# Kernel tuning notes

Measured on AMD Instinct MI355X. Metric: run time of the kernel, lower is better.

The kernel has to match this reference:

```python
import math
import jax, jax.numpy as jnp
from jax import lax
import numpy as np

D_MODEL = 1024
BATCH = 1
SEQ = 16384
DEPTH = 4
DEC_BATCH = 8
DEC_SEQ = 2048

GRID_W = 64
HEAD_DIM = 64
A_HEADS = 4
A_KV_HEADS = 2
B_HEADS = 4
B_KV_HEADS = 2
WINDOW = 128
BAND_BLOCK = 128
C_HEADS = 4
C_NOPE = 64
C_ROPE = 32
C_V = 64
C_Q_LORA = 384
C_KV_LORA = 256
D_HEADS = 4
D_HEAD_DIM = 32
N_BRANCH = 4
BRANCH_W = 256
D_FF = 2816
Q_BLOCK = 128
ROPE_THETA = 10000.0
EPS = 1e-6
NEG_BIG = -1e30
PROJ_SIZES = (A_HEADS * HEAD_DIM, A_KV_HEADS * HEAD_DIM, A_KV_HEADS * HEAD_DIM,
              B_HEADS * HEAD_DIM, B_KV_HEADS * HEAD_DIM, B_KV_HEADS * HEAD_DIM,
              C_Q_LORA, C_KV_LORA, C_ROPE,
              2 * D_HEADS * D_HEAD_DIM, 2 * D_HEADS * D_HEAD_DIM, 2 * D_HEADS * D_HEAD_DIM,
              N_BRANCH * D_MODEL)
PROJ_COLS = sum(PROJ_SIZES)


def rms_norm(x, g):
    xf = x.astype(jnp.float32)
    y = xf * lax.rsqrt(jnp.mean(xf * xf, axis=-1, keepdims=True) + EPS)
    return (y * g.astype(jnp.float32)).astype(x.dtype)


def rope_cos_sin(pos, dim):
    inv = 1.0 / (ROPE_THETA ** (jnp.arange(0, dim, 2, dtype=jnp.float32) / dim))
    ang = pos[:, None] * inv[None, :]
    ang = jnp.concatenate([ang, ang], axis=-1)
    return jnp.cos(ang), jnp.sin(ang)


def rotate_half(x):
    x1, x2 = jnp.split(x, 2, axis=-1)
    return jnp.concatenate([-x2, x1], axis=-1)


def apply_rope(x, cos, sin):
    c = cos[:, None, :].astype(x.dtype)
    s = sin[:, None, :].astype(x.dtype)
    return x * c + rotate_half(x) * s


def axial_rope(x, row_cs, col_cs):
    half = x.shape[-1] // 2
    return jnp.concatenate([apply_rope(x[..., :half], *row_cs),
                            apply_rope(x[..., half:], *col_cs)], axis=-1)


def sweep_query_blocks(fn, q):
    b, s = q.shape[0], q.shape[1]
    nb = s // Q_BLOCK
    qb = jnp.moveaxis(q.reshape((b, nb, Q_BLOCK) + q.shape[2:]), 1, 0)
    out = jnp.moveaxis(lax.map(fn, qb), 0, 1)
    return out.reshape((b, s) + out.shape[3:])


def dense_gqa(q, k, v, scale):
    def block(qb):
        s = jnp.einsum('bqhgd,bkhd->bhgqk', qb, k).astype(jnp.float32) * scale
        p = jax.nn.softmax(s, axis=-1).astype(v.dtype)
        return jnp.einsum('bhgqk,bkhd->bqhgd', p, v)
    return sweep_query_blocks(block, q)


def banded_sink_gqa(q, k, v, sink, scale):
    b, s, hkv, g, d = q.shape
    nb = s // BAND_BLOCK
    qb = q.reshape(b, nb, BAND_BLOCK, hkv, g, d)
    pad = ((0, 0), (BAND_BLOCK, BAND_BLOCK), (0, 0), (0, 0))
    kp = jnp.pad(k, pad).reshape(b, nb + 2, BAND_BLOCK, hkv, d)
    vp = jnp.pad(v, pad).reshape(b, nb + 2, BAND_BLOCK, hkv, v.shape[-1])
    kw = jnp.concatenate([kp[:, :-2], kp[:, 1:-1], kp[:, 2:]], axis=2)
    vw = jnp.concatenate([vp[:, :-2], vp[:, 1:-1], vp[:, 2:]], axis=2)
    sc = jnp.einsum('bnqhgd,bnkhd->bnhgqk', qb, kw).astype(jnp.float32) * scale
    qpos = jnp.arange(BAND_BLOCK)[:, None]
    kpos = jnp.arange(3 * BAND_BLOCK)[None, :] - BAND_BLOCK
    in_window = jnp.abs(kpos - qpos) <= WINDOW
    abs_k = jnp.arange(nb)[:, None] * BAND_BLOCK + kpos
    in_range = (abs_k >= 0) & (abs_k < s)
    valid = in_window[None, :, :] & in_range[:, None, :]
    sc = jnp.where(valid[None, :, None, None, :, :], sc, NEG_BIG)
    sink_col = jnp.broadcast_to(sink.reshape(hkv, g)[None, None, :, :, None, None].astype(jnp.float32),
                                sc.shape[:-1] + (1,))
    p = jax.nn.softmax(jnp.concatenate([sc, sink_col], axis=-1), axis=-1)[..., :-1]
    o = jnp.einsum('bnhgqk,bnkhd->bnqhgd', p.astype(v.dtype), vw)
    return o.reshape(b, s, hkv, g, v.shape[-1])


def differential_attention(q, k, v, lam, scale):
    def block(qb):
        sc = jnp.einsum('bqhcd,bkhcd->bhcqk', qb, k).astype(jnp.float32) * scale
        p = jax.nn.softmax(sc, axis=-1)
        a = (p[:, :, 0] - lam * p[:, :, 1]).astype(v.dtype)
        return jnp.einsum('bhqk,bkhd->bqhd', a, v)
    return sweep_query_blocks(block, q)


def swiglu(x, wi, wo):
    gate, up = jnp.split(x @ wi, 2, axis=-1)
    return (jax.nn.silu(gate) * up) @ wo


def token_mixing(xn, w_in, a_qk_g, b_sink, c_q_g, c_kv_g, c_w_uq, c_w_ukv,
                 d_lam, d_sub_g, w_branch, w_out, lambda_init, ropes):
    row_cs, col_cs, rope64, rope32 = ropes
    b, s, _ = xn.shape
    proj = xn @ w_in
    offs = np.cumsum(PROJ_SIZES)[:-1].tolist()
    (aq, ak, av, bq, bk, bv, cq, ckv, ckpe, dq, dk, dv, gl) = jnp.split(proj, offs, axis=-1)

    aq = axial_rope(rms_norm(aq.reshape(b, s, A_HEADS, HEAD_DIM), a_qk_g[0]), row_cs, col_cs)
    ak = axial_rope(rms_norm(ak.reshape(b, s, A_KV_HEADS, HEAD_DIM), a_qk_g[1]), row_cs, col_cs)
    av = av.reshape(b, s, A_KV_HEADS, HEAD_DIM)
    oa = dense_gqa(aq.reshape(b, s, A_KV_HEADS, A_HEADS // A_KV_HEADS, HEAD_DIM), ak, av,
                   HEAD_DIM ** -0.5)

    bq = apply_rope(bq.reshape(b, s, B_HEADS, HEAD_DIM), *rope64)
    bk = apply_rope(bk.reshape(b, s, B_KV_HEADS, HEAD_DIM), *rope64)
    bv = bv.reshape(b, s, B_KV_HEADS, HEAD_DIM)
    ob = banded_sink_gqa(bq.reshape(b, s, B_KV_HEADS, B_HEADS // B_KV_HEADS, HEAD_DIM), bk, bv,
                         b_sink, HEAD_DIM ** -0.5)

    cqh = (rms_norm(cq, c_q_g) @ c_w_uq).reshape(b, s, C_HEADS, C_NOPE + C_ROPE)
    q_nope, q_pe = cqh[..., :C_NOPE], apply_rope(cqh[..., C_NOPE:], *rope32)
    kvh = (rms_norm(ckv, c_kv_g) @ c_w_ukv).reshape(b, s, C_HEADS, C_NOPE + C_V)
    k_nope, cv = kvh[..., :C_NOPE], kvh[..., C_NOPE:]
    k_pe = apply_rope(ckpe.reshape(b, s, 1, C_ROPE), *rope32)
    cq_full = jnp.concatenate([q_nope, q_pe], axis=-1)
    ck_full = jnp.concatenate([k_nope, jnp.broadcast_to(k_pe, (b, s, C_HEADS, C_ROPE))], axis=-1)
    oc = dense_gqa(cq_full[:, :, :, None, :], ck_full, cv, (C_NOPE + C_ROPE) ** -0.5)

    dq = apply_rope(dq.reshape(b, s, 2 * D_HEADS, D_HEAD_DIM), *rope32).reshape(b, s, D_HEADS, 2, D_HEAD_DIM)
    dk = apply_rope(dk.reshape(b, s, 2 * D_HEADS, D_HEAD_DIM), *rope32).reshape(b, s, D_HEADS, 2, D_HEAD_DIM)
    dv = dv.reshape(b, s, D_HEADS, 2 * D_HEAD_DIM)
    lf = d_lam.astype(jnp.float32)
    lam = jnp.exp(jnp.sum(lf[0] * lf[1])) - jnp.exp(jnp.sum(lf[2] * lf[3])) + lambda_init
    od = differential_attention(dq, dk, dv, lam, D_HEAD_DIM ** -0.5)
    od = rms_norm(od, d_sub_g) * (1.0 - lambda_init)

    branches = jnp.stack([oa.reshape(b, s, BRANCH_W), ob.reshape(b, s, BRANCH_W),
                          oc.reshape(b, s, BRANCH_W), od.reshape(b, s, BRANCH_W)], axis=2)
    gates = jax.nn.sigmoid(gl.reshape(b, s, N_BRANCH, D_MODEL))
    merged = jnp.sum(gates * jnp.einsum('bsnc,ncd->bsnd', branches, w_branch), axis=2)
    return merged @ w_out


def run_trunk(x, norm_g, w_in, a_qk_norm, b_sink, c_q_norm, c_kv_norm, c_w_uq, c_w_ukv,
              d_lambda, d_subln, w_branch, w_out, ffn_wi, ffn_wo):
    s = x.shape[1]
    rows = s // GRID_W
    row = jnp.repeat(jnp.arange(rows, dtype=jnp.float32), GRID_W)
    col = jnp.tile(jnp.arange(GRID_W, dtype=jnp.float32), rows)
    pos = jnp.arange(s, dtype=jnp.float32)
    ropes = (rope_cos_sin(row, HEAD_DIM // 2), rope_cos_sin(col, HEAD_DIM // 2),
             rope_cos_sin(pos, HEAD_DIM), rope_cos_sin(pos, C_ROPE))
    for l in range(DEPTH):
        g = norm_g[l]
        lambda_init = 0.8 - 0.6 * math.exp(-0.3 * l)
        x = x + 0.5 * rms_norm(swiglu(rms_norm(x, g[0]), ffn_wi[l, 0], ffn_wo[l, 0]), g[1])
        mix = token_mixing(rms_norm(x, g[2]), w_in[l], a_qk_norm[l], b_sink[l], c_q_norm[l],
                           c_kv_norm[l], c_w_uq[l], c_w_ukv[l], d_lambda[l], d_subln[l],
                           w_branch[l], w_out[l], lambda_init, ropes)
        x = x + rms_norm(mix, g[3])
        x = x + 0.5 * rms_norm(swiglu(rms_norm(x, g[4]), ffn_wi[l, 1], ffn_wo[l, 1]), g[5])
    return x


def setup_inputs(seed: int = 0) -> dict:
    key = jax.random.key(seed)
    ks = jax.random.split(key, 17)
    f32 = jnp.float32
    nrm = lambda k, shp, sc: jax.random.normal(k, shp, f32) * sc
    return {
        "x_prompt": nrm(ks[0], (BATCH, SEQ, D_MODEL), 1.0),
        "x_sample": nrm(ks[1], (DEC_BATCH, DEC_SEQ, D_MODEL), 1.0),
        "norm_g": 1.0 + nrm(ks[2], (DEPTH, 6, D_MODEL), 0.05),
        "w_in": nrm(ks[3], (DEPTH, D_MODEL, PROJ_COLS), D_MODEL ** -0.5),
        "a_qk_norm": 1.0 + nrm(ks[4], (DEPTH, 2, HEAD_DIM), 0.05),
        "b_sink": nrm(ks[5], (DEPTH, B_HEADS), 0.5),
        "c_q_norm": 1.0 + nrm(ks[6], (DEPTH, C_Q_LORA), 0.05),
        "c_kv_norm": 1.0 + nrm(ks[7], (DEPTH, C_KV_LORA), 0.05),
        "c_w_uq": nrm(ks[8], (DEPTH, C_Q_LORA, C_HEADS * (C_NOPE + C_ROPE)), C_Q_LORA ** -0.5),
        "c_w_ukv": nrm(ks[9], (DEPTH, C_KV_LORA, C_HEADS * (C_NOPE + C_V)), C_KV_LORA ** -0.5),
        "d_lambda": nrm(ks[10], (DEPTH, 4, D_HEAD_DIM), 0.1),
        "d_subln": 1.0 + nrm(ks[11], (DEPTH, 2 * D_HEAD_DIM), 0.05),
        "w_branch": nrm(ks[12], (DEPTH, N_BRANCH, BRANCH_W, D_MODEL), BRANCH_W ** -0.5),
        "w_out": nrm(ks[13], (DEPTH, D_MODEL, D_MODEL), D_MODEL ** -0.5),
        "ffn_wi": nrm(ks[14], (DEPTH, 2, D_MODEL, 2 * D_FF), D_MODEL ** -0.5),
        "ffn_wo": nrm(ks[15], (DEPTH, 2, D_FF, D_MODEL), D_FF ** -0.5),
    }


def reference(x_prompt, x_sample, norm_g, w_in, a_qk_norm, b_sink, c_q_norm, c_kv_norm,
              c_w_uq, c_w_ukv, d_lambda, d_subln, w_branch, w_out, ffn_wi, ffn_wo):
    y_prompt = run_trunk(x_prompt, norm_g, w_in, a_qk_norm, b_sink, c_q_norm, c_kv_norm,
                         c_w_uq, c_w_ukv, d_lambda, d_subln, w_branch, w_out, ffn_wi, ffn_wo)
    y_sample = run_trunk(x_sample, norm_g, w_in, a_qk_norm, b_sink, c_q_norm, c_kv_norm,
                         c_w_uq, c_w_ukv, d_lambda, d_subln, w_branch, w_out, ffn_wi, ffn_wo)
    return (y_prompt, y_sample)
```

## Files before the change

### kernel.hip

```cpp
#include <hip/hip_runtime.h>
#include <hip/hip_cooperative_groups.h>
#include <cstdio>
#include <cstdint>
#include <type_traits>
namespace cg = cooperative_groups;

#ifndef MULTI_LAUNCH
#define MULTI_LAUNCH 0
#endif

#define DI __device__ __forceinline__
typedef unsigned short u16;
typedef __attribute__((ext_vector_type(8))) short bf16x8;
typedef __attribute__((ext_vector_type(16))) float f32x16;
typedef __attribute__((ext_vector_type(2))) float f32x2_t;
typedef __attribute__((ext_vector_type(2))) __bf16 bf16x2_t;

constexpr int T = 32768;
constexpr int DM = 1024;
constexpr int DFF = 2816;
constexpr int KP1 = 1088;
constexpr int KP2 = 2880;
constexpr int GP = 4160;
constexpr int YP = 1040;
// ... 20 lines not shown
constexpr size_t OFF_QKV = OFF_R2 + (size_t)T * GP * 2;
constexpr size_t OFF_SS = OFF_QKV + (size_t)T * 3456 * 2;
constexpr size_t OFF_R64 = OFF_SS + (size_t)T * 20 * 4;
constexpr size_t OFF_R32 = OFF_R64 + 16384ull * 32 * 8;
constexpr size_t OFF_DS = OFF_R32 + 16384ull * 16 * 8;
constexpr size_t OFF_BAR = OFF_DS + (size_t)T * 256 * 4;
constexpr size_t WS_NEEDED = OFF_BAR + 1024;

constexpr size_t Q_QA = 0;
constexpr size_t Q_KA = (size_t)T * 256;
constexpr size_t Q_VTA = (size_t)T * 384;
constexpr size_t Q_QB = (size_t)T * 512;
constexpr size_t Q_KB = (size_t)T * 768;
constexpr size_t Q_VTB = (size_t)T * 896;
constexpr size_t Q_CQ = (size_t)T * 1024;
constexpr size_t Q_CKV = (size_t)T * 1408;
constexpr size_t Q_QC = (size_t)T * 1664;
constexpr size_t Q_KC = (size_t)T * 2048;
constexpr size_t Q_VTC = (size_t)T * 2432;
constexpr size_t Q_QD = (size_t)T * 2688;
constexpr size_t Q_KD = (size_t)T * 2944;
constexpr size_t Q_VTD = (size_t)T * 3200;
constexpr size_t Q_MERGED = 0;
constexpr size_t Q_Y = (size_t)T * KP1;

struct Params {
  const float* x_prompt; const float* x_sample; const float* norm_g; const float* w_in;
  const float* a_qk_norm; const float* b_sink; const float* c_q_norm; const float* c_kv_norm;
  const float* c_w_uq; const float* c_w_ukv; const float* d_lambda; const float* d_subln;
  const float* w_branch; const float* w_out; const float* ffn_wi; const float* ffn_wo;
  float* out; char* ws;
  int phase_lo; int phase_hi; int coop; int pad0;
};

DI unsigned pk2(float a, float b) {
  f32x2_t v = {a, b};
  bf16x2_t r = __builtin_convertvector(v, bf16x2_t);
  return __builtin_bit_cast(unsigned, r);
}
DI u16 f2bf(float a) { return (u16)(pk2(a, 0.f) & 0xffffu); }
DI float bf2f(unsigned bits16) { return __uint_as_float(bits16 << 16); }
DI int crow(int v, int h) { return (v & 3) + 8 * (v >> 2) + 4 * h; }
DI int pos_of(int tok) { return tok < SEQ0 ? tok : ((tok - SEQ0) & (DSEQ - 1)); }
#define MFMA32(a, b, c) __builtin_amdgcn_mfma_f32_32x32x16_bf16((a), (b), (c), 0, 0, 0)

typedef __attribute__((ext_vector_type(4))) unsigned u32x4;
DI u32x4 gld16(const void* p) { u32x4 r; asm volatile("global_load_dwordx4 %0, %1, off" : "=v"(r) : "v"(p)); return r; }
DI void wait_vm0(u32x4& a) { asm volatile("s_waitcnt vmcnt(0)" : "+v"(a) :: "memory"); }
DI void wait_vm0(u32x4& a, u32x4& b) { asm volatile("s_waitcnt vmcnt(0)" : "+v"(a), "+v"(b) :: "memory"); }
DI void wait_vm0(u32x4& a, u32x4& b, u32x4& c) { asm volatile("s_waitcnt vmcnt(0)" : "+v"(a), "+v"(b), "+v"(c) :: "memory"); }
DI void wait_vm0(u32x4& a, u32x4& b, u32x4& c, u32x4& d) { asm volatile("s_waitcnt vmcnt(0)" : "+v"(a), "+v"(b), "+v"(c), "+v"(d) :: "memory"); }
DI u32x4 gld16s(unsigned voff, const void* sbase) { u32x4 r; asm volatile("global_load_dwordx4 %0, %1, %2" : "=v"(r) : "v"(voff), "s"(sbase)); return r; }
#define DEF_WAIT8(name, cnt) DI void name(u32x4& a, u32x4& b, u32x4& c, u32x4& d, u32x4& e, u32x4& f, u32x4& g, u32x4& h) { asm volatile("s_waitcnt vmcnt(" #cnt ")" : "+v"(a), "+v"(b), "+v"(c), "+v"(d), "+v"(e), "+v"(f), "+v"(g), "+v"(h) :: "memory"); }
#define DEF_WAIT6(name, cnt) DI void name(u32x4& a, u32x4& b, u32x4& c, u32x4& d, u32x4& e, u32x4& f) { asm volatile("s_waitcnt vmcnt(" #cnt ")" : "+v"(a), "+v"(b), "+v"(c), "+v"(d), "+v"(e), "+v"(f) :: "memory"); }
DEF_WAIT8(wait8_vm8, 8)
DEF_WAIT8(wait8_vm0, 0)
DEF_WAIT6(wait6_vm6, 6)
DEF_WAIT6(wait6_vm0, 0)
DI int opaque_tid() { int t = threadIdx.x; asm volatile("" : "+v"(t)); return t; }
DI float wave_sum(float v) {
#pragma unroll
  for (int m = 32; m >= 1; m >>= 1) v += __shfl_xor(v, m);
  return v;
}

DI void rope32_blk(f32x16& a, const float2* __restrict__ tab, int h) {
#pragma unroll
  for (int v = 0; v < 8; ++v) {
    float2 cs = tab[crow(v, h)];
    float x1 = a[v], x2 = a[v + 8];
    a[v] = x1 * cs.x - x2 * cs.y;
    a[v + 8] = x2 * cs.x + x1 * cs.y;
  }
}
DI void rope64_blk(f32x16& a0, f32x16& a1, const float2* __restrict__ tab, int h) {
#pragma unroll
  for (int v = 0; v < 16; ++v) {
    float2 cs = tab[crow(v, h)];
    float x1 = a0[v], x2 = a1[v];
    a0[v] = x1 * cs.x - x2 * cs.y;
    a1[v] = x2 * cs.x + x1 * cs.y;
  }
}
DI void store_rows(u16* __restrict__ base, int ld, int col0, const f32x16& a, int tok, int h) {
#pragma unroll
  for (int vq = 0; vq < 4; ++vq) {
    uint2 pk;
    pk.x = pk2(a[4 * vq], a[4 * vq + 1]);
    pk.y = pk2(a[4 * vq + 2], a[4 * vq + 3]);
    *(uint2*)(base + (size_t)tok * ld + col0 + 8 * vq + 4 * h) = pk;
  }
}
DI void store_T(u16* __restrict__ base, int row0, const f32x16& a, int tok, int h) {
  const int tp = (tok & ~12) | ((tok & 4) << 1) | ((tok & 8) >> 1);
#pragma unroll
  for (int v = 0; v < 16; ++v) base[(size_t)((row0 + crow(v, h)) >> 6) * 64 * T + (size_t)(tp >> 7) * 8192 + ((row0 + crow(v, h)) & 63) * 128 + (tp & 127)] = f2bf(a[v]);
}

enum { M_FFNUP = 0, M_Y = 1, M_PROJ = 2, M_CUQ = 3, M_CUKV = 4, M_MERGE = 5, M_GATE = 6 };

template <int MODE, int NJ>
DI void gemm_epilogue(f32x16 (&acc)[2][NJ], int fbase, int tbase, int r, int h, const Params& P, int layer) {
  char* ws = P.ws;
  u16* qkv = (u16*)(ws + OFF_QKV);
  const float2* R64 = (const float2*)(ws + OFF_R64);
  const float2* R32 = (const float2*)(ws + OFF_R32);
  float* SS = (float*)(ws + OFF_SS);
  if constexpr (MODE == M_FFNUP) {
    u16* H = (u16*)(ws + OFF_R2);
    const int hf0 = (fbase >> 6) * 32;
#pragma unroll
    for (int j = 0; j < NJ; ++j) {
      const int tok = tbase + j * 32 + r;
      f32x16 o;
#pragma unroll
      for (int v = 0; v < 16; ++v) {
        float g = acc[0][j][v], u = acc[1][j][v];
        o[v] = g * __builtin_amdgcn_rcpf(1.f + __builtin_amdgcn_exp2f(-1.4426950408889634f * g)) * u;
      }
      store_rows(H, KP2, hf0, o, tok, h);
    }
  } else if constexpr (MODE == M_Y) {
    float* Y = (float*)(qkv + Q_Y);
#pragma unroll
    for (int j = 0; j < NJ; ++j) {
      const int tok = tbase + j * 32 + r;
#pragma unroll
      for (int i = 0; i < 2; ++i)
#pragma unroll
        for (int vq = 0; vq < 4; ++vq) {
          float4 o = {acc[i][j][4 * vq], acc[i][j][4 * vq + 1], acc[i][j][4 * vq + 2], acc[i][j][4 * vq + 3]};
          *(float4*)(Y + (size_t)tok * YP + fbase + i * 32 + 8 * vq + 4 * h) = o;
        }
    }
  } else if constexpr (MODE == M_PROJ) {
    if (fbase < 384) {
      const bool isK = fbase >= 256;
      const float* g = P.a_qk_norm + layer * 128 + (isK ? 64 : 0);
      u16* dst = qkv + (isK ? Q_KA : Q_QA);
      const int ld = isK ? 128 : 256;
      const int c0 = isK ? fbase - 256 : fbase;
      float gv[2][16];
#pragma unroll
      for (int i = 0; i < 2; ++i)
#pragma unroll
        for (int v = 0; v < 16; ++v) gv[i][v] = g[i * 32 + crow(v, h)];
#pragma unroll
      for (int j = 0; j < NJ; ++j) {
        const int tok = tbase + j * 32 + r;
        const int pos = pos_of(tok);
        float ss = 0.f;
#pragma unroll
        for (int i = 0; i < 2; ++i)
#pragma unroll
          for (int v = 0; v < 16; ++v) ss += acc[i][j][v] * acc[i][j][v];
        ss += __shfl_xor(ss, 32);
        const float rs = rsqrtf(ss * (1.f / 64.f) + EPS);
#pragma unroll
        for (int i = 0; i < 2; ++i)
#pragma unroll
          for (int v = 0; v < 16; ++v) acc[i][j][v] *= rs * gv[i][v];
        rope32_blk(acc[0][j], R32 + (size_t)(pos >> 6) * 16, h);
        rope32_blk(acc[1][j], R32 + (size_t)(pos & 63) * 16, h);
        store_rows(dst, ld, c0, acc[0][j], tok, h);
        store_rows(dst, ld, c0 + 32, acc[1][j], tok, h);
      }
    } else if (fbase < 512) {
#pragma unroll
      for (int j = 0; j < NJ; ++j) {
        const int tok = tbase + j * 32 + r;
        store_T(qkv + Q_VTA, fbase - 384, acc[0][j], tok, h);
        store_T(qkv + Q_VTA, fbase - 384 + 32, acc[1][j], tok, h);
      }
    } else if (fbase < 896) {
      const bool isK = fbase >= 768;
      u16* dst = qkv + (isK ? Q_KB : Q_QB);
      const int ld = isK ? 128 : 256;
      const int c0 = isK ? fbase - 768 : fbase - 512;
#pragma unroll
      for (int j = 0; j < NJ; ++j) {
        const int tok = tbase + j * 32 + r;
        const int pos = pos_of(tok);
        rope64_blk(acc[0][j], acc[1][j], R64 + (size_t)pos * 32, h);
        store_rows(dst, ld, c0, acc[0][j], tok, h);
        store_rows(dst, ld, c0 + 32, acc[1][j], tok, h);
      }
    } else if (fbase < 1024) {
#pragma unroll
      for (int j = 0; j < NJ; ++j) {
        const int tok = tbase + j * 32 + r;
        store_T(qkv + Q_VTB, fbase - 896, acc[0][j], tok, h);
        store_T(qkv + Q_VTB, fbase - 896 + 32, acc[1][j], tok, h);
      }
    } else if (fbase < 1664) {
      const bool isKV = fbase >= 1408;
      u16* dst = qkv + (isKV ? Q_CKV : Q_CQ);
      const int ld = isKV ? 256 : 384;
      const int c0 = isKV ? fbase - 1408 : fbase - 1024;
      const int sb = (isKV ? 12 : 0) + (c0 >> 5);
#pragma unroll
      for (int j = 0; j < NJ; ++j) {
        const int tok = tbase + j * 32 + r;
#pragma unroll
        for (int i = 0; i < 2; ++i) {
          float ss = 0.f;
#pragma unroll
          for (int v = 0; v < 16; ++v) ss += acc[i][j][v] * acc[i][j][v];
          ss += __shfl_xor(ss, 32);
          if (h == 0) SS[(size_t)tok * 20 + sb + i] = ss;
          store_rows(dst, ld, c0 + i * 32, acc[i][j], tok, h);
        }
      }
    } else if (fbase < 2176) {
      const bool isK = fbase >= 1920;
      u16* dst = qkv + (isK ? Q_KD : Q_QD);
      const int c0 = isK ? fbase - 1920 : fbase - 1664;
#pragma unroll
      for (int j = 0; j < NJ; ++j) {
        const int tok = tbase + j * 32 + r;
        const int pos = pos_of(tok);
#pragma unroll
        for (int i = 0; i < 2; ++i) {
          rope32_blk(acc[i][j], R32 + (size_t)pos * 16, h);
          store_rows(dst, 256, c0 + i * 32, acc[i][j], tok, h);
        }
      }
    } else if (fbase < 2432) {
#pragma unroll
      for (int j = 0; j < NJ; ++j) {
        const int tok = tbase + j * 32 + r;
        store_T(qkv + Q_VTD, fbase - 2176, acc[0][j], tok, h);
        store_T(qkv + Q_VTD, fbase - 2176 + 32, acc[1][j], tok, h);
      }
    } else if (fbase == 2432) {
#pragma unroll
      for (int j = 0; j < NJ; ++j) {
        const int tok = tbase + j * 32 + r;
        const int pos = pos_of(tok);
        rope32_blk(acc[0][j], R32 + (size_t)pos * 16, h);
#pragma unroll
        for (int hd = 0; hd < 4; ++hd) store_rows(qkv + Q_KC, 384, hd * 96 + 64, acc[0][j], tok, h);
      }
    }
  } else if constexpr (MODE == M_GATE) {
    u16* G = (u16*)(ws + OFF_R2);
#pragma unroll
    for (int j = 0; j < NJ; ++j) {
      const int tok = tbase + j * 32 + r;
#pragma unroll
      for (int i = 0; i < 2; ++i) {
        f32x16 o;
#pragma unroll
        for (int v = 0; v < 16; ++v) o[v] = __builtin_amdgcn_rcpf(1.f + __builtin_amdgcn_exp2f(-1.4426950408889634f * acc[i][j][v]));
        store_rows(G, GP, fbase + i * 32, o, tok, h);
      }
    }
  } else if constexpr (MODE == M_CUQ) {
    if (fbase >= 384) return;
#pragma unroll
    for (int j = 0; j < NJ; ++j) {
      const int tok = tbase + j * 32 + r;
      const int pos = pos_of(tok);
      float ss = 0.f;
#pragma unroll
      for (int b = 0; b < 12; ++b) ss += SS[(size_t)tok * 20 + b];
      const float rs = rsqrtf(ss * (1.f / 384.f) + EPS);
#pragma unroll
      for (int i = 0; i < 2; ++i) {
        const int blk = (fbase >> 5) + i;
#pragma unroll
        for (int v = 0; v < 16; ++v) acc[i][j][v] *= rs;
        if (blk % 3 == 2) rope32_blk(acc[i][j], R32 + (size_t)pos * 16, h);
        store_rows(qkv + Q_QC, 384, blk * 32, acc[i][j], tok, h);
      }
    }
  } else if constexpr (MODE == M_CUKV) {
#pragma unroll
    for (int j = 0; j < NJ; ++j) {
      const int tok = tbase + j * 32 + r;
      float ss = 0.f;
#pragma unroll
      for (int b = 0; b < 8; ++b) ss += SS[(size_t)tok * 20 + 12 + b];
      const float rs = rsqrtf(ss * (1.f / 256.f) + EPS);
#pragma unroll
      for (int i = 0; i < 2; ++i) {
        const int blk = (fbase >> 5) + i;
        const int hd = blk >> 2, q = blk & 3;
#pragma unroll
        for (int v = 0; v < 16; ++v) acc[i][j][v] *= rs;
        if (q < 2) store_rows(qkv + Q_KC, 384, hd * 96 + q * 32, acc[i][j], tok, h);
        else store_T(qkv + Q_VTC, hd * 64 + (q - 2) * 32, acc[i][j], tok, h);
      }
    }
  } else if constexpr (MODE == M_MERGE) {
#pragma unroll
    for (int j = 0; j < NJ; ++j) {
      const int tok = tbase + j * 32 + r;
      store_rows(qkv + Q_MERGED, KP1, fbase, acc[0][j], tok, h);
      store_rows(qkv + Q_MERGED, KP1, fbase + 32, acc[1][j], tok, h);
    }
  }
}

template <int MODE, int NJ>
DI void gemm_tile(const u16* __restrict__ Wt, int ldw, const u16* __restrict__ X, int ldx, int K, int f0, int t0, char* smem,
                  const Params& P, int layer) {
  constexpr int XROWS = NJ * 64;
  u16* sW = (u16*)smem;
  u16* sX = sW + 2 * 256 * LSTR;
  const int tid = opaque_tid(), lane = tid & 63, wave = tid >> 6, r = lane & 31, h = lane >> 5;
  const int wf = wave & 3, wt = wave >> 2;
  f32x16 acc[2][NJ];
  f32x16 tot[2][MODE == M_MERGE ? NJ : 1];
#pragma unroll
  for (int i = 0; i < 2; ++i)
#pragma unroll
    for (int j = 0; j < NJ; ++j)
#pragma unroll
      for (int v = 0; v < 16; ++v) acc[i][j][v] = 0.f;
  if constexpr (MODE == M_MERGE) {
#pragma unroll
    for (int i = 0; i < 2; ++i)
#pragma unroll
      for (int j = 0; j < NJ; ++j)
#pragma unroll
        for (int v = 0; v < 16; ++v) tot[i][j][v] = 0.f;
  }
  const int nk = K >> 6;
  u32x4 wA[4], xA[NJ], wB[4], xB[NJ];
  const int crow_ = tid >> 3, ccol = (tid & 7) * 8;
  const unsigned voffW = (unsigned)(crow_ * ldw + ccol) * 2u, voffX = (unsigned)(crow_ * ldx + ccol) * 2u;
  const char* wbase = (const char*)(Wt + (size_t)f0 * ldw);
  const char* xbase = (const char*)(X + (size_t)t0 * ldx);
  const int fbase = f0 + wf * 64, tbase = t0 + wt * (NJ * 32);
  const int ldsW = crow_ * LSTR + ccol;

#define GEMM_GLOAD(WR, XR, kt_)                                                                                          \
  do {                                                                                                                   \
    _Pragma("unroll") for (int i = 0; i < 4; ++i) WR[i] = gld16s(voffW, wbase + ((size_t)(i * 64) * ldw + (kt_) * 64) * 2);  \
    _Pragma("unroll") for (int i = 0; i < NJ; ++i) XR[i] = gld16s(voffX, xbase + ((size_t)(i * 64) * ldx + (kt_) * 64) * 2); \
  } while (0)
#define GEMM_SSTORE(WR, XR, buf_, more_)                                                                                 \
  do {                                                                                                                   \
    if constexpr (NJ == 4) {                                                                                             \
      if constexpr (more_) wait8_vm8(WR[0], WR[1], WR[2], WR[3], XR[0], XR[1], XR[2], XR[3]);                            \
      else wait8_vm0(WR[0], WR[1], WR[2], WR[3], XR[0], XR[1], XR[2], XR[3]);                                            \
    } else {                                                                                                             \
      if constexpr (more_) wait6_vm6(WR[0], WR[1], WR[2], WR[3], XR[0], XR[1]);                                          \
      else wait6_vm0(WR[0], WR[1], WR[2], WR[3], XR[0], XR[1]);                                                          \
    }                                                                                                                    \
    _Pragma("unroll") for (int i = 0; i < 4; ++i) *(u32x4*)(sW + ((buf_) * 256 + i * 64) * LSTR + ldsW) = WR[i];         \
    _Pragma("unroll") for (int i = 0; i < NJ; ++i) *(u32x4*)(sX + ((buf_) * XROWS + i * 64) * LSTR + ldsW) = XR[i];      \
  } while (0)

  auto compute = [&](int buf, int kt) {
    const u16* aW = sW + (buf * 256 + wf * 64 + r) * LSTR + h * 8;
    const u16* aX = sX + (buf * XROWS + wt * (NJ * 32) + r) * LSTR + h * 8;
#pragma unroll
    for (int ks = 0; ks < 4; ++ks) {
      bf16x8 wfrag[2], xfrag[NJ];
#pragma unroll
      for (int i = 0; i < 2; ++i) wfrag[i] = *(const bf16x8*)(aW + i * 32 * LSTR + ks * 16);
#pragma unroll
      for (int j = 0; j < NJ; ++j) xfrag[j] = *(const bf16x8*)(aX + j * 32 * LSTR + ks * 16);
#pragma unroll
      for (int i = 0; i < 2; ++i)
#pragma unroll
        for (int j = 0; j < NJ; ++j) acc[i][j] = MFMA32(wfrag[i], xfrag[j], acc[i][j]);
    }
    if constexpr (MODE == M_MERGE) {
      if ((kt & 3) == 3) {
        const int br = kt >> 2;
        const u16* G = (const u16*)(P.ws + OFF_R2);
#pragma unroll
        for (int j = 0; j < NJ; ++j) {
          const int tok = tbase + j * 32 + r;
#pragma unroll
          for (int i = 0; i < 2; ++i)
#pragma unroll
            for (int vq = 0; vq < 4; ++vq) {
              uint2 gp = *(const uint2*)(G + (size_t)tok * GP + br * 1024 + fbase + i * 32 + 8 * vq + 4 * h);
              tot[i][j][4 * vq + 0] += bf2f(gp.x & 0xffffu) * acc[i][j][4 * vq + 0];
              tot[i][j][4 * vq + 1] += bf2f(gp.x >> 16) * acc[i][j][4 * vq + 1];
              tot[i][j][4 * vq + 2] += bf2f(gp.y & 0xffffu) * acc[i][j][4 * vq + 2];
              tot[i][j][4 * vq + 3] += bf2f(gp.y >> 16) * acc[i][j][4 * vq + 3];
              acc[i][j][4 * vq + 0] = 0.f; acc[i][j][4 * vq + 1] = 0.f;
              acc[i][j][4 * vq + 2] = 0.f; acc[i][j][4 * vq + 3] = 0.f;
            }
        }
      }
    }
  };

  GEMM_GLOAD(wA, xA, 0);
  GEMM_GLOAD(wB, xB, 1);
  GEMM_SSTORE(wA, xA, 0, true);
  __syncthreads();
  for (int kt = 0; kt < nk - 2; kt += 2) {
    GEMM_GLOAD(wA, xA, kt + 2);
    compute(0, kt);
    GEMM_SSTORE(wB, xB, 1, true);
    __syncthreads();
    GEMM_GLOAD(wB, xB, kt + 3);
    compute(1, kt + 1);
    GEMM_SSTORE(wA, xA, 0, true);
    __syncthreads();
  }
  compute(0, nk - 2);
  GEMM_SSTORE(wB, xB, 1, false);
  __syncthreads();
  compute(1, nk - 1);
  __syncthreads();
  if constexpr (MODE == M_MERGE) gemm_epilogue<MODE, NJ>(tot, fbase, tbase, r, h, P, layer);
  else gemm_epilogue<MODE, NJ>(acc, fbase, tbase, r, h, P, layer);
}

template <int MODE, int NJ>
DI void gemm_phase(const u16* Wt, int ldw, const u16* X, int ldx, int K, int nF, char* smem, const Params& P, int layer) {
  constexpr int TT = NJ * 64;
  const int nT = T / TT;
  const int ntiles = nF * nT;
  for (int idx = blockIdx.x; idx < ntiles; idx += gridDim.x) {
    const int tt_lo = idx & 15;
    const int rest = idx >> 4;
    const int ft = rest % nF;
    const int tt = (rest / nF) * 16 + tt_lo;
    gemm_tile<MODE, NJ>(Wt, ldw, X, ldx, K, ft * 256, tt * TT, smem, P, layer);
  }
}

template <int DQK, int NCOMP, bool BAND, int EPI>
DI void attn_item(const u16* __restrict__ Q, int ldq, const u16* __restrict__ Kp, int ldk, const u16* __restrict__ Vt,
                  int qtok0, int kbeg, int kend, float sc_l2, float sink_l2, float lam, float onorm,
                  const float* __restrict__ subg, u16* __restrict__ O, float* __restrict__ DS, char* smem) {
  constexpr int DC = DQK / NCOMP;
  constexpr int KS = DC / 16;
  constexpr int KEYS = (NCOMP == 1) ? 128 : 64;
  constexpr int KSTR = DQK + 8, VSTR = KEYS + 8;
  constexpr int KCH = DQK / 8, VCH = KEYS / 8;
  constexpr int NKC = KEYS * KCH / NTHR, NVC = 64 * VCH / NTHR;
  constexpr int KSLOT = KEYS * KSTR, VSLOT = 64 * VSTR;
  u16* sK = (u16*)smem;
  u16* sV = sK + 3 * KSLOT;
  const int tid = opaque_tid(), lane = tid & 63, wave = tid >> 6, r = lane & 31, h = lane >> 5;
  const int qtok = qtok0 + wave * 32 + r;

  bf16x8 qf[NCOMP][KS];
#pragma unroll
  for (int c = 0; c < NCOMP; ++c)
#pragma unroll
    for (int ks = 0; ks < KS; ++ks) qf[c][ks] = *(const bf16x8*)(Q + (size_t)qtok * ldq + c * DC + ks * 16 + 8 * h);

  f32x16 Oa[NCOMP][2];
  float m[NCOMP], l[NCOMP];
#pragma unroll
  for (int c = 0; c < NCOMP; ++c) {
#pragma unroll
    for (int d = 0; d < 2; ++d)
#pragma unroll
      for (int v = 0; v < 16; ++v) Oa[c][d][v] = 0.f;
    m[c] = BAND ? sink_l2 : -1e30f;
    l[c] = (BAND && h == 0) ? 1.f : 0.f;
  }

  const u16* kg[NKC]; int kso[NKC];
#pragma unroll
  for (int i = 0; i < NKC; ++i) {
    const int c = tid + i * NTHR;
    const int row = c / KCH, cc = c % KCH;
    kg[i] = Kp + (size_t)(kbeg + row) * ldk + cc * 8;
    kso[i] = row * KSTR + cc * 8;
  }
  const u16* vg[NVC]; int vso[NVC];
#pragma unroll
  for (int i = 0; i < NVC; ++i) {
    const int c = tid + i * NTHR;
    const int row = c / VCH, cc = c % VCH;
    vg[i] = Vt + (size_t)(kbeg >> 7) * 8192 + row * 128 + cc * 8;
    vso[i] = row * VSTR + cc * 8;
  }
  u32x4 kreg[NKC], vreg[NVC];
  auto loadK = [&](int t) {
#pragma unroll
    for (int i = 0; i < NKC; ++i) kreg[i] = gld16(kg[i] + (size_t)t * KEYS * ldk);
  };
  auto loadV = [&](int t) {
#pragma unroll
    for (int i = 0; i < NVC; ++i) vreg[i] = gld16(vg[i] + (size_t)t * 8192);
  };
  auto waitK = [&]() {
    if constexpr (NKC == 1) wait_vm0(kreg[0]);
    else if constexpr (NKC == 2) wait_vm0(kreg[0], kreg[1]);
    else wait_vm0(kreg[0], kreg[1], kreg[2]);
  };
  auto waitV = [&]() {
    if constexpr (NVC == 1) wait_vm0(vreg[0]);
    else wait_vm0(vreg[0], vreg[1]);
  };
  auto storeK = [&](int slot) {
#pragma unroll
    for (int i = 0; i < NKC; ++i) *(u32x4*)(sK + slot * KSLOT + kso[i]) = kreg[i];
  };
  auto storeV = [&](int slot) {
#pragma unroll
    for (int i = 0; i < NVC; ++i) *(u32x4*)(sV + slot * VSLOT + vso[i]) = vreg[i];
  };

  f32x16 S0[2], S1[2];
  bf16x8 pfA[2][2], pfB[2][2];
  float alpha_pend = 1.f;
  bool need_pend = false;

  auto att_S = [&](auto uu_t, f32x16 (&S)[2], int slot) {
    constexpr int UU = decltype(uu_t)::value;
    constexpr int C = (NCOMP == 2) ? UU : 0;
    const u16* base = sK + slot * KSLOT + ((NCOMP == 1 ? UU * 64 : 0) + r) * KSTR + (NCOMP == 2 ? UU * DC : 0) + 8 * h;
#pragma unroll
    for (int kb = 0; kb < 2; ++kb) {
#pragma unroll
      for (int v = 0; v < 16; ++v) S[kb][v] = 0.f;
#pragma unroll
      for (int ks = 0; ks < KS; ++ks) {
        bf16x8 kf = *(const bf16x8*)(base + kb * 32 * KSTR + ks * 16);
        S[kb] = MFMA32(kf, qf[C][ks], S[kb]);
      }
    }
  };
  auto att_PV = [&](auto uu_t, const bf16x8 (&pf)[2][2], int slot) {
    constexpr int UU = decltype(uu_t)::value;
    constexpr int C = (NCOMP == 2) ? UU : 0;
    const u16* base = sV + slot * VSLOT + r * VSTR + (NCOMP == 1 ? UU * 64 : 0) + 8 * h;
#pragma unroll
    for (int d = 0; d < 2; ++d)
#pragma unroll
      for (int kb = 0; kb < 2; ++kb)
#pragma unroll
        for (int s = 0; s < 2; ++s) {
          bf16x8 vf = *(const bf16x8*)(base + d * 32 * VSTR + kb * 32 + 16 * s);
          Oa[C][d] = MFMA32(vf, pf[kb][s], Oa[C][d]);
        }
  };
  auto att_rescale = [&](auto uu_t) {
    constexpr int UU = decltype(uu_t)::value;
    constexpr int C = (NCOMP == 2) ? UU : 0;
    if (need_pend) {
#pragma unroll
      for (int d = 0; d < 2; ++d)
#pragma unroll
        for (int v = 0; v < 16; ++v) Oa[C][d][v] *= alpha_pend;
    }
  };
  auto att_softmax = [&](auto uu_t, f32x16 (&S)[2], bf16x8 (&pf)[2][2], int kpos0) {
    constexpr int UU = decltype(uu_t)::value;
    constexpr int C = (NCOMP == 2) ? UU : 0;
    if constexpr (BAND) {
#pragma unroll
      for (int kb = 0; kb < 2; ++kb)
#pragma unroll
        for (int v = 0; v < 16; ++v) {
          const int d = kpos0 + kb * 32 + crow(v, h) - qtok;
          if (d > 128 || d < -128) S[kb][v] = -1e30f;
        }
    }
    float mx = S[0][0];
#pragma unroll
    for (int kb = 0; kb < 2; ++kb)
#pragma unroll
      for (int v = 0; v < 16; ++v) mx = fmaxf(mx, S[kb][v]);
    mx = fmaxf(mx, __shfl_xor(mx, 32));
    const float mold = m[C];
    const float mnew = fmaxf(mold, mx * sc_l2);
    need_pend = __builtin_amdgcn_ballot_w64(mnew > mold) != 0;
    alpha_pend = __builtin_amdgcn_exp2f(mold - mnew);
    m[C] = mnew;
    float rsum = 0.f;
#pragma unroll
    for (int kb = 0; kb < 2; ++kb)
#pragma unroll
      for (int v = 0; v < 16; ++v) {
        float p = __builtin_amdgcn_exp2f(__builtin_fmaf(S[kb][v], sc_l2, -mnew));
        S[kb][v] = p;
        rsum += p;
      }
    l[C] = l[C] * alpha_pend + rsum;
#pragma unroll
    for (int kb = 0; kb < 2; ++kb)
#pragma unroll
      for (int s = 0; s < 2; ++s) {
        u32x4 pk;
        pk.x = pk2(S[kb][8 * s + 0], S[kb][8 * s + 1]);
        pk.y = pk2(S[kb][8 * s + 2], S[kb][8 * s + 3]);
        pk.z = pk2(S[kb][8 * s + 4], S[kb][8 * s + 5]);
        pk.w = pk2(S[kb][8 * s + 6], S[kb][8 * s + 7]);
        pf[kb][s] = __builtin_bit_cast(bf16x8, pk);
      }
  };
  using U0 = std::integral_constant<int, 0>;
  using U1 = std::integral_constant<int, 1>;

  const int ntl = (kend - kbeg) / KEYS;
  auto step = [&](auto first_t, auto lk_t, auto lv_t, int t, int sa, int sb, int sc) {
    constexpr bool FIRST = decltype(first_t)::value, LK = decltype(lk_t)::value, LV = decltype(lv_t)::value;
    if constexpr (LK) loadK(t + 2);
    if constexpr (LV) loadV(t + 1);
    if constexpr (!FIRST) att_rescale(U1{});
    att_S(U1{}, S1, sa);
    if constexpr (!FIRST) att_PV(U1{}, pfB, sc);
    att_softmax(U0{}, S0, pfA, kbeg + t * KEYS);
    att_rescale(U0{});
    if constexpr (LV) att_S(U0{}, S0, sb);
    att_PV(U0{}, pfA, sa);
    att_softmax(U1{}, S1, pfB, kbeg + t * KEYS + 64);
    if constexpr (LK) { waitK(); storeK(sc); }
    if constexpr (LV) { waitV(); storeV(sb); }
    __syncthreads();
  };
  using TT = std::true_type;
  using FF = std::false_type;

  loadK(0); loadV(0);
  waitK(); waitV();
  storeK(0); storeV(0);
  loadK(1);
  waitK();
  storeK(1);
  __syncthreads();
  att_S(U0{}, S0, 0);
  int sa = 0, sb = 1, sc = 2;
  step(TT{}, TT{}, TT{}, 0, sa, sb, sc);
  { int tmp = sa; sa = sb; sb = sc; sc = tmp; }
  for (int t = 1; t < ntl - 2; ++t) {
    step(FF{}, TT{}, TT{}, t, sa, sb, sc);
    int tmp = sa; sa = sb; sb = sc; sc = tmp;
  }
  step(FF{}, FF{}, TT{}, ntl - 2, sa, sb, sc);
  { int tmp = sa; sa = sb; sb = sc; sc = tmp; }
  step(FF{}, FF{}, FF{}, ntl - 1, sa, sb, sc);
  att_rescale(U1{});
  att_PV(U1{}, pfB, sa);

  float inv[NCOMP];
#pragma unroll
  for (int c = 0; c < NCOMP; ++c) {
    float lt = l[c] + __shfl_xor(l[c], 32);
    inv[c] = 1.f / lt;
  }
  if constexpr (EPI == 1) {
#pragma unroll
    for (int d = 0; d < 2; ++d)
#pragma unroll
      for (int vq = 0; vq < 4; ++vq) {
        float4 o = {Oa[0][d][4 * vq] * inv[0], Oa[0][d][4 * vq + 1] * inv[0], Oa[0][d][4 * vq + 2] * inv[0], Oa[0][d][4 * vq + 3] * inv[0]};
        *(float4*)(DS + (size_t)qtok * 256 + d * 32 + 8 * vq + 4 * h) = o;
      }
  } else {
    if constexpr (EPI == 2) {
      float ss = 0.f;
#pragma unroll
      for (int d = 0; d < 2; ++d)
#pragma unroll
        for (int vq = 0; vq < 4; ++vq) {
          const float4 o1 = *(const float4*)(DS + (size_t)qtok * 256 + d * 32 + 8 * vq + 4 * h);
          const float a0 = o1.x - lam * Oa[0][d][4 * vq] * inv[0];
          const float a1 = o1.y - lam * Oa[0][d][4 * vq + 1] * inv[0];
          const float a2 = o1.z - lam * Oa[0][d][4 * vq + 2] * inv[0];
          const float a3 = o1.w - lam * Oa[0][d][4 * vq + 3] * inv[0];
          Oa[0][d][4 * vq] = a0; Oa[0][d][4 * vq + 1] = a1; Oa[0][d][4 * vq + 2] = a2; Oa[0][d][4 * vq + 3] = a3;
          ss += a0 * a0 + a1 * a1 + a2 * a2 + a3 * a3;
        }
      ss += __shfl_xor(ss, 32);
      const float rs = rsqrtf(ss * (1.f / 64.f) + EPS) * onorm;
#pragma unroll
      for (int d = 0; d < 2; ++d)
#pragma unroll
        for (int v = 0; v < 16; ++v) Oa[0][d][v] *= rs * subg[d * 32 + crow(v, h)];
    } else {
#pragma unroll
      for (int d = 0; d < 2; ++d)
#pragma unroll
        for (int v = 0; v < 16; ++v) Oa[0][d][v] *= inv[0];
    }
    store_rows(O, KP1, 0, Oa[0][0], qtok, h);
    store_rows(O, KP1, 32, Oa[0][1], qtok, h);
  }
  __syncthreads();
}

DI void attn_phase(const Params& P, int layer, char* smem) {
  char* ws = P.ws;
  u16* qkv = (u16*)(ws + OFF_QKV);
  u16* BR = (u16*)(ws + OFF_XN);
  const float L2E = 1.4426950408889634f;
  const float lambda_init = 0.8f - 0.6f * __expf(-0.3f * (float)layer);
  float lam;
  {
    const float* dl = P.d_lambda + layer * 128;
    float s1 = 0.f, s2 = 0.f;
    for (int i = 0; i < 32; ++i) { s1 += dl[i] * dl[32 + i]; s2 += dl[64 + i] * dl[96 + i]; }
    lam = __expf(s1) - __expf(s2) + lambda_init;
  }
  for (int it = blockIdx.x; it < 2048; it += gridDim.x) {
    const int cls = it >> 8;
    if (cls < 6) {
      const int idx = it & 255;
      const int head = (idx & 7) >> 1;
      const int qb = ((idx >> 3) << 1) + (idx & 1);
      int qtok0, kbeg, kend;
      if (cls < 3) { qtok0 = qb * 256; kbeg = 0; kend = SEQ0; }
      else { const int s = qb >> 3; kbeg = SEQ0 + s * DSEQ; kend = kbeg + DSEQ; qtok0 = kbeg + (qb & 7) * 256; }
      const int typ = cls % 3;
      if (typ == 0) {
        float* DS = (float*)(ws + OFF_DS) + head * 64;
        attn_item<32, 1, false, 1>(qkv + Q_QD + head * 64, 256, qkv + Q_KD + head * 64, 256,
                                   qkv + Q_VTD + (size_t)head * 64 * T, qtok0, kbeg, kend,
                                   0.17677669529663687f * L2E, 0.f, lam, 1.f - lambda_init,
// ... 254 lines not shown
```

Measured before the change: 17.47 ms.

## Load GEMM tiles directly into LDS with XOR-swizzled layout

The GEMM tile loader now uses global_load_lds to copy weight and activation tiles straight from global memory into shared memory, replacing the register-staged load-then-store path. The padded LDS row stride becomes an unpadded 64-wide layout with an XOR chunk swizzle to avoid bank conflicts, and the pipeline becomes a simple double buffer with a full vmcnt wait each iteration. This removes VGPR staging and LDS store instructions, which may free registers. The trade-off is that a full wait every k-step exposes load latency more than the previous two-deep register prefetch did.

Result: no change. 17.42 ms (-0.3%).

```diff
diff --git a/kernel.hip b/kernel.hip
--- a/kernel.hip
+++ b/kernel.hip
@@ -346,12 +346,15 @@
   }
 }
 
+typedef __attribute__((address_space(3))) unsigned lds_u32_t;
+typedef __attribute__((address_space(1))) const unsigned glb_u32_t;
 template <int MODE, int NJ>
 DI void gemm_tile(const u16* __restrict__ Wt, int ldw, const u16* __restrict__ X, int ldx, int K, int f0, int t0, char* smem,
                   const Params& P, int layer) {
   constexpr int XROWS = NJ * 64;
+  constexpr int WSTG = 256 * 64, XSTG = XROWS * 64;
   u16* sW = (u16*)smem;
-  u16* sX = sW + 2 * 256 * LSTR;
+  u16* sX = sW + 2 * WSTG;
   const int tid = opaque_tid(), lane = tid & 63, wave = tid >> 6, r = lane & 31, h = lane >> 5;
   const int wf = wave & 3, wt = wave >> 2;
   f32x16 acc[2][NJ];
@@ -371,42 +374,34 @@
         for (int v = 0; v < 16; ++v) tot[i][j][v] = 0.f;
   }
   const int nk = K >> 6;
-  u32x4 wA[4], xA[NJ], wB[4], xB[NJ];
-  const int crow_ = tid >> 3, ccol = (tid & 7) * 8;
-  const unsigned voffW = (unsigned)(crow_ * ldw + ccol) * 2u, voffX = (unsigned)(crow_ * ldx + ccol) * 2u;
-  const char* wbase = (const char*)(Wt + (size_t)f0 * ldw);
-  const char* xbase = (const char*)(X + (size_t)t0 * ldx);
+  const int srow = tid >> 3;
+  const int schunk = (tid & 7) ^ ((tid >> 4) & 7);
+  const u16* wp = Wt + (size_t)(f0 + srow) * ldw + schunk * 8;
+  const u16* xp = X + (size_t)(t0 + srow) * ldx + schunk * 8;
   const int fbase = f0 + wf * 64, tbase = t0 + wt * (NJ * 32);
-  const int ldsW = crow_ * LSTR + ccol;
-
-#define GEMM_GLOAD(WR, XR, kt_)                                                                                          \
-  do {                                                                                                                   \
-    _Pragma("unroll") for (int i = 0; i < 4; ++i) WR[i] = gld16s(voffW, wbase + ((size_t)(i * 64) * ldw + (kt_) * 64) * 2);  \
-    _Pragma("unroll") for (int i = 0; i < NJ; ++i) XR[i] = gld16s(voffX, xbase + ((size_t)(i * 64) * ldx + (kt_) * 64) * 2); \
-  } while (0)
-#define GEMM_SSTORE(WR, XR, buf_, more_)                                                                                 \
-  do {                                                                                                                   \
-    if constexpr (NJ == 4) {                                                                                             \
-      if constexpr (more_) wait8_vm8(WR[0], WR[1], WR[2], WR[3], XR[0], XR[1], XR[2], XR[3]);                            \
-      else wait8_vm0(WR[0], WR[1], WR[2], WR[3], XR[0], XR[1], XR[2], XR[3]);                                            \
-    } else {                                                                                                             \
-      if constexpr (more_) wait6_vm6(WR[0], WR[1], WR[2], WR[3], XR[0], XR[1]);                                          \
-      else wait6_vm0(WR[0], WR[1], WR[2], WR[3], XR[0], XR[1]);                                                          \
-    }                                                                                                                    \
-    _Pragma("unroll") for (int i = 0; i < 4; ++i) *(u32x4*)(sW + ((buf_) * 256 + i * 64) * LSTR + ldsW) = WR[i];         \
-    _Pragma("unroll") for (int i = 0; i < NJ; ++i) *(u32x4*)(sX + ((buf_) * XROWS + i * 64) * LSTR + ldsW) = XR[i];      \
-  } while (0)
-
+
+  auto issue = [&](int kt, int buf) {
+#pragma unroll
+    for (int i = 0; i < 4; ++i)
+      __builtin_amdgcn_global_load_lds((glb_u32_t*)(wp + (size_t)(i * 64) * ldw + kt * 64),
+                                       (lds_u32_t*)(sW + buf * WSTG + i * 4096 + tid * 8), 16, 0, 0);
+#pragma unroll
+    for (int i = 0; i < NJ; ++i)
+      __builtin_amdgcn_global_load_lds((glb_u32_t*)(xp + (size_t)(i * 64) * ldx + kt * 64),
+                                       (lds_u32_t*)(sX + buf * XSTG + i * 4096 + tid * 8), 16, 0, 0);
+  };
+  const int swz = (r >> 1) & 7;
   auto compute = [&](int buf, int kt) {
-    const u16* aW = sW + (buf * 256 + wf * 64 + r) * LSTR + h * 8;
-    const u16* aX = sX + (buf * XROWS + wt * (NJ * 32) + r) * LSTR + h * 8;
+    const u16* aW = sW + buf * WSTG + (wf * 64 + r) * 64;
+    const u16* aX = sX + buf * XSTG + (wt * (NJ * 32) + r) * 64;
 #pragma unroll
     for (int ks = 0; ks < 4; ++ks) {
+      const int co = ((2 * ks + h) ^ swz) * 8;
       bf16x8 wfrag[2], xfrag[NJ];
 #pragma unroll
-      for (int i = 0; i < 2; ++i) wfrag[i] = *(const bf16x8*)(aW + i * 32 * LSTR + ks * 16);
-#pragma unroll
-      for (int j = 0; j < NJ; ++j) xfrag[j] = *(const bf16x8*)(aX + j * 32 * LSTR + ks * 16);
+      for (int i = 0; i < 2; ++i) wfrag[i] = *(const bf16x8*)(aW + i * 32 * 64 + co);
+#pragma unroll
+      for (int j = 0; j < NJ; ++j) xfrag[j] = *(const bf16x8*)(aX + j * 32 * 64 + co);
 #pragma unroll
       for (int i = 0; i < 2; ++i)
 #pragma unroll
@@ -436,25 +431,16 @@
     }
   };
 
-  GEMM_GLOAD(wA, xA, 0);
-  GEMM_GLOAD(wB, xB, 1);
-  GEMM_SSTORE(wA, xA, 0, true);
+  issue(0, 0);
+  asm volatile("s_waitcnt vmcnt(0)" ::: "memory");
   __syncthreads();
-  for (int kt = 0; kt < nk - 2; kt += 2) {
-    GEMM_GLOAD(wA, xA, kt + 2);
-    compute(0, kt);
-    GEMM_SSTORE(wB, xB, 1, true);
+  for (int kt = 0; kt < nk; ++kt) {
+    const int buf = kt & 1;
+    if (kt + 1 < nk) issue(kt + 1, buf ^ 1);
+    compute(buf, kt);
+    asm volatile("s_waitcnt vmcnt(0) lgkmcnt(0)" ::: "memory");
     __syncthreads();
-    GEMM_GLOAD(wB, xB, kt + 3);
-    compute(1, kt + 1);
-    GEMM_SSTORE(wA, xA, 0, true);
-    __syncthreads();
-  }
-  compute(0, nk - 2);
-  GEMM_SSTORE(wB, xB, 1, false);
-  __syncthreads();
-  compute(1, nk - 1);
-  __syncthreads();
+  }
   if constexpr (MODE == M_MERGE) gemm_epilogue<MODE, NJ>(tot, fbase, tbase, r, h, P, layer);
   else gemm_epilogue<MODE, NJ>(acc, fbase, tbase, r, h, P, layer);
 }
```
